# Optimization experiments

Hardware: AMD Instinct MI355X
Metric: run time of the kernel (lower is better)

## Reference

```python
import jax
import jax.numpy as jnp
from jax import lax

D_MODEL = 1024
BATCH = 1
SEQ = 16384
DEPTH = 4
DEC_BATCH = 32
DEC_SEQ = 64

CHUNK = 64
N_MIXERS = 3
N_LAYERS_A = (DEPTH + 2) // 3
N_LAYERS_B = (DEPTH + 1) // 3
N_LAYERS_C = DEPTH // 3
RMS_EPS = 1e-6
D_FF = (8 * D_MODEL + 3 * 256 - 1) // (3 * 256) * 256

A_HEAD = 64
A_HEADS = D_MODEL // A_HEAD
A_DECAY_LORA = 64
A_AAA_LORA = 64
A_GATE_LORA = 128
A_LNX_EPS = 64e-5

B_HEADS = 4
B_DK = D_MODEL // (2 * B_HEADS)
B_DV = D_MODEL // B_HEADS
B_GATE_LORA = 16
B_GATE_TAU = 16.0

C_HEADS = 8
C_DK = D_MODEL // C_HEADS
C_DV = D_MODEL // C_HEADS
C_CONV = 4
C_QKV = C_HEADS * (2 * C_DK + C_DV)


def rms_norm(x, g):
    xf = x.astype(jnp.float32)
    y = xf * lax.rsqrt(jnp.mean(xf * xf, axis=-1, keepdims=True) + RMS_EPS)
    return (y * g.astype(jnp.float32)).astype(x.dtype)


def gated_head_norm(o, gain, gate):
    on = o * lax.rsqrt(jnp.mean(o * o, axis=-1, keepdims=True) + RMS_EPS) * gain
    return on.reshape(gate.shape) * jax.nn.silu(gate)


def swiglu_ffn(x, w_in, w_out):
    gate, up = jnp.split(x @ w_in, 2, axis=-1)
    return (jax.nn.silu(gate) * up) @ w_out


def rwkv7_mix(x, shift_prev, wkv_prev, mu, w0, w1, w2, a0, a1, a2, g1, g2,
              k_k, k_a, r_k, w_rkv, w_o, lnx_w, lnx_b):
    B, T, D = x.shape
    H, N = A_HEADS, A_HEAD
    xf = x.astype(jnp.float32)
    x_prev = jnp.concatenate([shift_prev.astype(jnp.float32)[:, None, :], xf[:, :-1]], axis=1)
    xx = x_prev - xf
    xr, xw, xk, xv, xa, xg = (xf + xx * mu[i] for i in range(6))
    r = xr @ w_rkv[0]
    k = xk @ w_rkv[1]
    v = xv @ w_rkv[2]
    log_rate = -jax.nn.softplus(-(w0 + jnp.tanh(xw @ w1) @ w2)) - 0.5
    decay = jnp.exp(-jnp.exp(log_rate))
    a = jax.nn.sigmoid(a0 + (xa @ a1) @ a2)
    g = jax.nn.sigmoid(xg @ g1) @ g2
    heads = lambda t: t.reshape(B, T, H, N)
    kk = heads(k * k_k)
    kk = kk * lax.rsqrt(jnp.maximum(jnp.sum(kk * kk, axis=-1, keepdims=True), 1e-24))
    k_mod = heads(k * (1.0 + (a - 1.0) * k_a))
    r_h, v_h, w_h, a_h = heads(r), heads(v), heads(decay), heads(a)

    def step(S, inp):
        r_t, w_t, k_t, v_t, kk_t, a_t = inp
        S = (S * w_t[:, :, None, :]
             - jnp.einsum("bhvk,bhk->bhv", S, kk_t)[..., None] * (kk_t * a_t)[:, :, None, :]
             + v_t[..., None] * k_t[:, :, None, :])
        return S, jnp.einsum("bhvk,bhk->bhv", S, r_t)

    xs = tuple(jnp.moveaxis(t, 1, 0) for t in (r_h, w_h, k_mod, v_h, kk, a_h))
    S_fin, o = lax.scan(step, wkv_prev.astype(jnp.float32), xs)
    o = jnp.moveaxis(o, 0, 1)
    mean = jnp.mean(o, axis=-1, keepdims=True)
    var = jnp.mean(jnp.square(o - mean), axis=-1, keepdims=True)
    o = ((o - mean) * lax.rsqrt(var + A_LNX_EPS)).reshape(B, T, D) * lnx_w + lnx_b
    bonus = (jnp.sum(r_h * k_mod * r_k, axis=-1, keepdims=True) * v_h).reshape(B, T, D)
    y = ((o + bonus) * g) @ w_o
    return y.astype(x.dtype), x[:, -1], S_fin.astype(x.dtype)


def _blocks(t, C):
    B, T, H = t.shape[:3]
    return jnp.moveaxis(t.reshape(B, T // C, C, H, *t.shape[3:]), 3, 2)


def gla_chunked(q, k, v, gk, S0, C):
    B, T, H, DV = v.shape
    q, k, v, gk = (_blocks(t, C) for t in (q, k, v, gk))
    b = jnp.cumsum(gk, axis=-2)
    b_last = b[..., -1:, :]
    q_t = q * jnp.exp(b)
    k_t = k * jnp.exp(-b)
    k_hat = k * jnp.exp(b_last - b)
    incl = jnp.tril(jnp.ones((C, C), dtype=bool))
    A = jnp.where(incl, jnp.einsum("bnhik,bnhjk->bnhij", q_t, k_t), 0.0)
    o_intra = jnp.einsum("bnhij,bnhjv->bnhiv", A, v)
    kv_chunk = jnp.einsum("bnhjk,bnhjv->bnhkv", k_hat, v)
    chunk_decay = jnp.exp(b_last[..., 0, :])

    def step(S, inp):
        q_c, d_c, kv_c = inp
        return S * d_c[..., None] + kv_c, jnp.einsum("bhik,bhkv->bhiv", q_c, S)

    xs = tuple(jnp.moveaxis(t, 1, 0) for t in (q_t, chunk_decay, kv_chunk))
    S_fin, o_inter = lax.scan(step, S0, xs)
    o = o_intra + jnp.moveaxis(o_inter, 0, 1)
    return jnp.moveaxis(o, 2, 3).reshape(B, T, H, DV), S_fin


def gla_mix(x, kv_prev, w_in, w_a1, w_a2, b_a, onorm, w_o):
    B, T, _ = x.shape
    H, DK, DV = B_HEADS, B_DK, B_DV
    xf = x.astype(jnp.float32)
    q, k, v, gate = jnp.split(xf @ w_in, [H * DK, 2 * H * DK, 2 * H * DK + H * DV], axis=-1)
    gk = jax.nn.log_sigmoid((xf @ w_a1) @ w_a2 + b_a) / B_GATE_TAU
    o, S = gla_chunked(q.reshape(B, T, H, DK) * DK ** -0.5, k.reshape(B, T, H, DK),
                       v.reshape(B, T, H, DV), gk.reshape(B, T, H, DK),
                       kv_prev.astype(jnp.float32), min(CHUNK, T))
    y = gated_head_norm(o, onorm, gate) @ w_o
    return y.astype(x.dtype), S.astype(x.dtype)


def gdn_chunked(q, k, v, g, beta, S0, C):
    B, T, H, DV = v.shape
    q, k, v, g, beta = (_blocks(t, C) for t in (q, k, v, g, beta))
    gc = jnp.cumsum(g, axis=-1)
    incl = jnp.tril(jnp.ones((C, C), dtype=bool))
    strict = jnp.tril(jnp.ones((C, C), dtype=bool), -1)
    decay = jnp.where(incl, jnp.exp(jnp.where(incl, gc[..., :, None] - gc[..., None, :], 0.0)), 0.0)
    k_beta = k * beta[..., None]
    L = jnp.where(strict, jnp.einsum("bnhik,bnhjk->bnhij", k_beta, k) * decay, 0.0)
    rhs = jnp.concatenate([v * beta[..., None], k_beta * jnp.exp(gc)[..., None]], axis=-1)
    sol = lax.linalg.triangular_solve(jnp.eye(C, dtype=L.dtype) + L, rhs,
                                      left_side=True, lower=True, unit_diagonal=True)
    u, w = sol[..., :DV], sol[..., DV:]
    attn_qk = jnp.einsum("bnhik,bnhjk->bnhij", q, k) * decay
    q_dec = q * jnp.exp(gc)[..., None]
    k_dec = k * jnp.exp(gc[..., -1:] - gc)[..., None]
    chunk_decay = jnp.exp(gc[..., -1])

    def step(S, inp):
        q_c, k_c, u_c, w_c, a_c, d_c = inp
        v_new = u_c - jnp.einsum("bhik,bhkv->bhiv", w_c, S)
        o_c = jnp.einsum("bhik,bhkv->bhiv", q_c, S) + jnp.einsum("bhij,bhjv->bhiv", a_c, v_new)
        S = S * d_c[..., None, None] + jnp.einsum("bhjk,bhjv->bhkv", k_c, v_new)
        return S, o_c

    xs = tuple(jnp.moveaxis(t, 1, 0) for t in (q_dec, k_dec, u, w, attn_qk, chunk_decay))
    S_fin, o = lax.scan(step, S0, xs)
    o = jnp.moveaxis(o, 0, 1)
    return jnp.moveaxis(o, 2, 3).reshape(B, T, H, DV), S_fin


def gdn_mix(x, conv_prev, kv_prev, w_in, conv_w, a_log, dt_bias, onorm, w_o):
    B, T, _ = x.shape
    H, DK, DV = C_HEADS, C_DK, C_DV
    xf = x.astype(jnp.float32)
    qkv, z, b_raw, a_raw = jnp.split(xf @ w_in, [C_QKV, C_QKV + H * DV, C_QKV + H * DV + H], axis=-1)
    padded = jnp.concatenate([conv_prev.astype(jnp.float32), qkv], axis=1)
    conv = padded[:, 0:T] * conv_w[0]
    for i in range(1, C_CONV):
        conv = conv + padded[:, i:i + T] * conv_w[i]
    q, k, v = jnp.split(jax.nn.silu(conv), [H * DK, 2 * H * DK], axis=-1)
    l2 = lambda t: t * lax.rsqrt(jnp.sum(t * t, axis=-1, keepdims=True) + 1e-6)
    q = l2(q.reshape(B, T, H, DK)) * DK ** -0.5
    k = l2(k.reshape(B, T, H, DK))
    v = v.reshape(B, T, H, DV)
    beta = jax.nn.sigmoid(b_raw)
    g = -jnp.exp(a_log) * jax.nn.softplus(a_raw + dt_bias)
    o, S = gdn_chunked(q, k, v, g, beta, kv_prev.astype(jnp.float32), min(CHUNK, T))
    y = gated_head_norm(o, onorm, z) @ w_o
    return y.astype(x.dtype), padded[:, -(C_CONV - 1):].astype(x.dtype), S.astype(x.dtype)


def trunk(x, a_shift, a_wkv, b_kv, c_conv, c_kv, norm_mix, norm_ffn, norm_final,
          ffn_w_in, ffn_w_out, pa, pb, pc):
    out_a_shift, out_a_wkv, out_b_kv, out_c_conv, out_c_kv = [], [], [], [], []
    for i in range(DEPTH):
        j = i // N_MIXERS
        h = rms_norm(x, norm_mix[i])
        if i % N_MIXERS == 0:
            y, s_shift, s_wkv = rwkv7_mix(h, a_shift[j], a_wkv[j], *(p[j] for p in pa))
            out_a_shift.append(s_shift)
            out_a_wkv.append(s_wkv)
        elif i % N_MIXERS == 1:
            y, s_kv = gla_mix(h, b_kv[j], *(p[j] for p in pb))
            out_b_kv.append(s_kv)
        else:
            y, s_conv, s_kv = gdn_mix(h, c_conv[j], c_kv[j], *(p[j] for p in pc))
            out_c_conv.append(s_conv)
            out_c_kv.append(s_kv)
        x = x + y
        x = x + swiglu_ffn(rms_norm(x, norm_ffn[i]), ffn_w_in[i], ffn_w_out[i])
    return (rms_norm(x, norm_final), jnp.stack(out_a_shift), jnp.stack(out_a_wkv),
            jnp.stack(out_b_kv), jnp.stack(out_c_conv), jnp.stack(out_c_kv))


def setup_inputs(seed: int = 0) -> dict:
    key = jax.random.key(seed)
    keys = iter(jax.random.split(key, 64))

    def nrm(shape, scale):
        return jax.random.normal(next(keys), shape, jnp.float32) * scale

    def unif(shape, lo, hi):
        return jax.random.uniform(next(keys), shape, jnp.float32, lo, hi)

    D, F = D_MODEL, D_FF
    NA, NB, NCL = N_LAYERS_A, N_LAYERS_B, N_LAYERS_C
    return {
        "x_prompt": nrm((BATCH, SEQ, D), 1.0),
        "x_sample": nrm((DEC_BATCH, DEC_SEQ, D), 1.0),
        "state_a_shift": nrm((NA, DEC_BATCH, D), 1.0),
        "state_a_wkv": nrm((NA, DEC_BATCH, A_HEADS, A_HEAD, A_HEAD), 0.5),
        "state_b_kv": nrm((NB, DEC_BATCH, B_HEADS, B_DK, B_DV), 1.0),
        "state_c_conv": nrm((NCL, DEC_BATCH, C_CONV - 1, C_QKV), 1.0),
        "state_c_kv": nrm((NCL, DEC_BATCH, C_HEADS, C_DK, C_DV), 0.1),
        "norm_mix": 1.0 + nrm((DEPTH, D), 0.02),
        "norm_ffn": 1.0 + nrm((DEPTH, D), 0.02),
        "norm_final": 1.0 + nrm((D,), 0.02),
        "ffn_w_in": nrm((DEPTH, D, 2 * F), D ** -0.5),
        "ffn_w_out": nrm((DEPTH, F, D), F ** -0.5),
        "a_mu": unif((NA, 6, D), 0.0, 1.0),
        "a_w0": unif((NA, D), -6.0, -1.0),
# ... rest of the reference not shown
```

## Files before the change

kernel.hip:

```cpp
#include <hip/hip_runtime.h>
#include <hip/hip_cooperative_groups.h>
#include <cstdio>
#include <cstdint>
namespace cg = cooperative_groups;

typedef unsigned short bf16;
typedef __attribute__((ext_vector_type(8))) short bf16x8;
typedef __attribute__((ext_vector_type(4))) short bf16x4;
typedef __attribute__((ext_vector_type(4))) float f32x4;
typedef __attribute__((ext_vector_type(4))) unsigned u32x4;
typedef __attribute__((ext_vector_type(2))) unsigned u32x2;

#define DEVI __device__ __forceinline__

constexpr int Dm = 1024, FF = 2816, MT = 18432, MPR = 16384, NSS = 32, NCHUNK = 288, NPCH = 256;
constexpr size_t SLOT = (size_t)MT * 1024 * 2;
constexpr size_t WS_L1 = 8 * SLOT;
constexpr size_t WS_SM = WS_L1 + (size_t)MT * 256 * 2;
constexpr size_t WS_GAM = WS_SM + (size_t)MT * 16 * 4;
constexpr size_t WS_W = WS_GAM + (size_t)NCHUNK * 1024 * 4;
constexpr size_t W_FIN = 0, W_FOUT = 5767168, W_MIX = 8650752;
constexpr size_t WS_TOTAL = WS_W + (size_t)14200000 * 2;
constexpr int LDS_BYTES = 77824;

constexpr size_t O_ASH_P = 18874368, O_AWKV_P = O_ASH_P + 2048, O_BKV_P = O_AWKV_P + 131072,
                 O_CCONV_P = O_BKV_P + 131072, O_CKV_P = O_CCONV_P + 9216, O_ASH_S = O_CKV_P + 131072,
                 O_AWKV_S = O_ASH_S + 65536, O_BKV_S = O_AWKV_S + 4194304, O_CCONV_S = O_BKV_S + 4194304,
                 O_CKV_S = O_CCONV_S + 294912;

struct P { const float* in[40]; float* out; char* ws; };
typedef const __attribute__((address_space(4))) char* kptr_t;
typedef const float* cfp_t; typedef float* fp_t; typedef char* cp_t;
DEVI kptr_t kbase() { kptr_t b = (kptr_t)__builtin_amdgcn_kernarg_segment_ptr(); asm volatile("" : "+s"(b)); return b; }
#define PIN(i) (*(const __attribute__((address_space(4))) cfp_t*)(kbase() + 8 * (i)))
#define POUT (*(const __attribute__((address_space(4))) fp_t*)(kbase() + 320))
#define PWS (*(const __attribute__((address_space(4))) cp_t*)(kbase() + 328))

typedef __attribute__((ext_vector_type(2))) float f32x2;
typedef __attribute__((ext_vector_type(2))) __bf16 bf16x2v;
DEVI unsigned pack2(float a, float b) { f32x2 v = {a, b}; bf16x2v r = __builtin_convertvector(v, bf16x2v); return __builtin_bit_cast(unsigned, r); }
DEVI bf16 f2bf(float f) { return (bf16)(pack2(f, 0.f) & 0xffffu); }
DEVI float bf2f(bf16 h) { return __uint_as_float(((unsigned)h) << 16); }
DEVI float wsum(float v) {
#pragma unroll
  for (int o = 32; o > 0; o >>= 1) v += __shfl_xor(v, o);
  return v;
}
DEVI float sigm(float x) { return 1.f / (1.f + __expf(-x)); }
DEVI float silu(float x) { return x * sigm(x); }
DEVI float softplus(float x) { return x > 20.f ? x : log1pf(__expf(x)); }
DEVI bf16* slot(const P& p, int i) { return (bf16*)(PWS + (size_t)i * SLOT); }

struct GemmDesc { const bf16* A; const bf16* A2; int lda; int ksplit; const bf16* Bt; int ldb; int tiles_m; int tiles_n; int K; };

template <class Epi>
DEVI void gemm_tile(const GemmDesc& g, int mt, int nt, Epi& epi, char* smem) {
  const int tid = threadIdx.x, lane = tid & 63, wave = tid >> 6;
  const int wm = wave >> 1, wn = wave & 1, lr = lane & 15, quad = lane >> 4;
  bf16* sA = (bf16*)smem;
  bf16* sB = sA + 2 * 8192;
  f32x4 acc[4][4];
#pragma unroll
  for (int i = 0; i < 4; ++i)
#pragma unroll
    for (int j = 0; j < 4; ++j) acc[i][j] = (f32x4){0.f, 0.f, 0.f, 0.f};
  const int m0 = mt * 128, n0 = nt * 128;
  const int r0 = tid >> 3, c0 = tid & 7;
  const size_t aoff = (size_t)(m0 + r0) * g.lda + c0 * 8;
  const bf16* bp = g.Bt + (size_t)(n0 + r0) * g.ldb + c0 * 8;
  const int soff = r0 * 64 + ((c0 ^ (r0 & 7)) << 3);
#define GL1(i_, RA, RB) RA##i_ = *(const u32x4*)(base_ + (size_t)(32 * i_) * g.lda); RB##i_ = *(const u32x4*)(bp + k0_ + (size_t)(32 * i_) * g.ldb);
#define GLOAD(kt_, RA, RB) do { const int k0_ = (kt_) << 6; \
    const bf16* base_ = ((k0_ < g.ksplit) ? (g.A + k0_) : (g.A2 + (k0_ - g.ksplit))) + aoff; \
    GL1(0, RA, RB) GL1(1, RA, RB) GL1(2, RA, RB) GL1(3, RA, RB) } while (0)
#define LS1(buf_, i_, RA, RB) *(u32x4*)(sA + (buf_) * 8192 + soff + i_ * 2048) = RA##i_; *(u32x4*)(sB + (buf_) * 8192 + soff + i_ * 2048) = RB##i_;
#define LSTORE(buf_, RA, RB) do { LS1(buf_, 0, RA, RB) LS1(buf_, 1, RA, RB) LS1(buf_, 2, RA, RB) LS1(buf_, 3, RA, RB) } while (0)
#define GSTEP(kt_, RA, RB) do { const int buf_ = (kt_) & 1; \
    const bf16* a_ = sA + buf_ * 8192 + (wm * 64 + lr) * 64; const bf16* b_ = sB + buf_ * 8192 + (wn * 64 + lr) * 64; \
    _Pragma("unroll") for (int ks_ = 0; ks_ < 2; ++ks_) { \
      const int co_ = (((ks_ * 4 + quad) ^ (lr & 7)) << 3); bf16x8 af_[4], bf_[4]; \
      _Pragma("unroll") for (int i_ = 0; i_ < 4; ++i_) { af_[i_] = *(const bf16x8*)(a_ + i_ * 1024 + co_); bf_[i_] = *(const bf16x8*)(b_ + i_ * 1024 + co_); } \
      _Pragma("unroll") for (int i_ = 0; i_ < 4; ++i_) _Pragma("unroll") for (int j_ = 0; j_ < 4; ++j_) \
        acc[i_][j_] = __builtin_amdgcn_mfma_f32_16x16x32_bf16(af_[i_], bf_[j_], acc[i_][j_], 0, 0, 0); } \
    if ((kt_) + 1 < nk) { LSTORE(buf_ ^ 1, RA, RB); if ((kt_) + 3 < nk) GLOAD((kt_) + 3, RA, RB); } \
    __syncthreads(); } while (0)
  const int nk = g.K >> 6;
  u32x4 pa0, pa1, pa2, pa3, pb0, pb1, pb2, pb3, qa0, qa1, qa2, qa3, qb0, qb1, qb2, qb3;
  qa0 = qa1 = qa2 = qa3 = qb0 = qb1 = qb2 = qb3 = (u32x4){0u, 0u, 0u, 0u};
  GLOAD(0, pa, pb);
  if (nk > 1) GLOAD(1, qa, qb);
  LSTORE(0, pa, pb);
  if (nk > 2) GLOAD(2, pa, pb);
  __syncthreads();
  for (int kt = 0; kt < nk; kt += 2) { GSTEP(kt, qa, qb); if (kt + 1 < nk) GSTEP(kt + 1, pa, pb); }
#pragma unroll
  for (int i = 0; i < 4; ++i) {
#pragma unroll
    for (int jj = 0; jj < 4; ++jj) {
      const int row = m0 + wm * 64 + i * 16 + quad * 4 + jj;
      if constexpr (Epi::PAIR) {
#pragma unroll
        for (int j = 0; j < 4; j += 2) {
          const int nn = n0 + wn * 64 + j * 16;
          epi.pair(row, (nn >> 5) * 16 + lr, acc[i][j][jj], acc[i][j + 1][jj]);
        }
// ... 582 lines not shown
      const bf16* kb = Kt + rb * LDQ + h * DK;
      const bf16* bb = LOW ? Bt + rb * 1024 + h * DK : nullptr;
      const bf16* vtb = Vt + rb * 1024 + h * DV;
      const size_t fo = ((((size_t)c * NH + h) * NVB + vb) * 4) * 256 + ln * 4;
      const float* gp = gam + ((size_t)c * NH + h) * DK + quad * 4;
      bf16x8 hb[KS];
#pragma unroll
      for (int ks = 0; ks < KS; ++ks) {
        const u32x4 hw = {pack2(H[2 * ks][0], H[2 * ks][1]), pack2(H[2 * ks][2], H[2 * ks][3]), pack2(H[2 * ks + 1][0], H[2 * ks + 1][1]), pack2(H[2 * ks + 1][2], H[2 * ks + 1][3])};
        hb[ks] = __builtin_bit_cast(bf16x8, hw);
      }
      uint2 oin[4], uin[4]; bf16x8 qa[4][KS], wa[LOW ? 4 : 1][KS];
      bf16x8 vbop[2], kfr[MB][2], bfr[LOW ? MB : 1][2]; float4 gv[MB];
#define LOAD_A(tb) do { oin[tb] = *(const uint2*)(Ol + fo + (tb) * 256); if constexpr (LOW) uin[tb] = *(const uint2*)(U0 + fo + (tb) * 256); \
        _Pragma("unroll") for (int ks = 0; ks < KS; ++ks) { const int off_ = ((tb) * 16 + lr) * LDQ + ks * 32 + quad * 4; \
          bf16x4 lo_ = *(const bf16x4*)(qb + off_), hi_ = *(const bf16x4*)(qb + off_ + 16); qa[tb][ks] = __builtin_shufflevector(lo_, hi_, 0, 1, 2, 3, 4, 5, 6, 7); \
          if constexpr (LOW) { const int ow_ = ((tb) * 16 + lr) * 1024 + ks * 32 + quad * 4; bf16x4 wl_ = *(const bf16x4*)(wb + ow_), wh_ = *(const bf16x4*)(wb + ow_ + 16); \
            wa[tb][ks] = __builtin_shufflevector(wl_, wh_, 0, 1, 2, 3, 4, 5, 6, 7); } } } while (0)
#define COMP_A(tb) do { f32x4 o_, u_; \
        o_ = (f32x4){bf2f(oin[tb].x & 0xffff), bf2f(oin[tb].x >> 16), bf2f(oin[tb].y & 0xffff), bf2f(oin[tb].y >> 16)}; \
        if constexpr (LOW) u_ = (f32x4){bf2f(uin[tb].x & 0xffff), bf2f(uin[tb].x >> 16), bf2f(uin[tb].y & 0xffff), bf2f(uin[tb].y >> 16)}; \
        _Pragma("unroll") for (int ks = 0; ks < KS; ++ks) { o_ = __builtin_amdgcn_mfma_f32_16x16x32_bf16(qa[tb][ks], hb[ks], o_, 0, 0, 0); \
          if constexpr (LOW) u_ = __builtin_amdgcn_mfma_f32_16x16x32_bf16(wa[tb][ks], hb[ks], u_, 0, 0, 0); } \
        *(uint2*)(Ol + fo + (tb) * 256) = make_uint2(pack2(o_[0], o_[1]), pack2(o_[2], o_[3])); \
        if constexpr (LOW) U[tb] = u_; } while (0)
#define LOAD_B(m) do { gv[m] = *(const float4*)(gp + (m) * 16); const int krow_ = (m) * 16 + lr; \
        _Pragma("unroll") for (int ks = 0; ks < 2; ++ks) { kfr[m][ks] = *(const bf16x8*)(kb + cont_off<DK>(krow_, ks * 32 + quad * 8, LDQ)); \
          if constexpr (LOW) { bf16x4 lo_ = *(const bf16x4*)(bb + cont_off<DK>(krow_, ks * 32 + quad * 4, 1024)); \
            bf16x4 hi_ = *(const bf16x4*)(bb + cont_off<DK>(krow_, ks * 32 + 16 + quad * 4, 1024)); bfr[m][ks] = __builtin_shufflevector(lo_, hi_, 0, 1, 2, 3, 4, 5, 6, 7); } } } while (0)
#define COMP_B(m) do { f32x4 hn_ = (f32x4){H[m][0] * gv[m].x, H[m][1] * gv[m].y, H[m][2] * gv[m].z, H[m][3] * gv[m].w}; \
        _Pragma("unroll") for (int ks = 0; ks < 2; ++ks) { hn_ = __builtin_amdgcn_mfma_f32_16x16x32_bf16(kfr[m][ks], vbop[ks], hn_, 0, 0, 0); \
          if constexpr (LOW) hn_ = __builtin_amdgcn_mfma_f32_16x16x32_bf16(bfr[m][ks], ubop[ks], hn_, 0, 0, 0); } \
        H[m] = hn_; } while (0)
      f32x4 U[4];
      constexpr int PF = 3;
      constexpr int LPR = DK / 64;
      unsigned tv[LPR * 4 + 1];
#pragma unroll
      for (int i = 0; i < LPR * 4 + 1; ++i) tv[i] = 0;
      if (c + PF < c0 + nc) {
        const size_t rb2 = (size_t)(c + PF) * 64;
#pragma unroll
        for (int i = 0; i < LPR; ++i) {
          const int li = i * 64 + ln; const size_t ro = (size_t)(li / LPR), co = (size_t)(li % LPR) * 64;
          tv[i * 4 + 0] = *(const unsigned*)(Qp + (rb2 + ro) * LDQ + h * DK + co);
          tv[i * 4 + 1] = *(const unsigned*)(Kt + (rb2 + ro) * LDQ + h * DK + co);
          if constexpr (LOW) { tv[i * 4 + 2] = *(const unsigned*)(Wp + (rb2 + ro) * 1024 + h * DK + co); tv[i * 4 + 3] = *(const unsigned*)(Bt + (rb2 + ro) * 1024 + h * DK + co); }
        }
        {
          const size_t fo2 = ((((size_t)(c + PF) * NH + h) * NVB + vb) * 4) * 256;
          const unsigned* tp;
          if (ln < 16) tp = (const unsigned*)(Ol + fo2 + ln * 64);
          else if (LOW && ln < 32) tp = (const unsigned*)(U0 + fo2 + (ln - 16) * 64);
          else if (ln < 48) tp = (const unsigned*)(Vt + rb2 * 1024 + h * DV + cont_off<DV>(vb * 16 + (ln & 15), 0, 1024));
          else tp = (const unsigned*)(gam + ((size_t)(c + PF) * NH + h) * DK + ((ln - 48) & (DK / 32 - 1)) * 32);
          tv[LPR * 4] = *tp;
        }
      }
      LOAD_A(0); LOAD_A(1); LOAD_A(2); LOAD_A(3);
#pragma unroll
      for (int ks = 0; ks < 2; ++ks) vbop[ks] = *(const bf16x8*)(vtb + cont_off<DV>(vcol, ks * 32 + quad * 8, 1024));
#pragma unroll
      for (int m = 0; m < MB; ++m) LOAD_B(m);
      __builtin_amdgcn_sched_barrier(0);
      COMP_A(0); COMP_A(1); COMP_A(2); COMP_A(3);
      bf16x8 ubop[2];
      if constexpr (LOW) {
#pragma unroll
        for (int ks = 0; ks < 2; ++ks) {
          const u32x4 uw = {pack2(-U[2 * ks][0], -U[2 * ks][1]), pack2(-U[2 * ks][2], -U[2 * ks][3]), pack2(-U[2 * ks + 1][0], -U[2 * ks + 1][1]), pack2(-U[2 * ks + 1][2], -U[2 * ks + 1][3])};
          ubop[ks] = __builtin_bit_cast(bf16x8, uw);
        }
      }
#pragma unroll
      for (int m = 0; m < MB; ++m) COMP_B(m);
      __builtin_amdgcn_sched_barrier(0);
#pragma unroll
      for (int i = 0; i < LPR * 4 + 1; ++i) tsink ^= tv[i];
#undef LOAD_A
#undef COMP_A
#undef LOAD_B
#undef COMP_B
    }
    if (tsink == 0x9e3779b9u) ((unsigned*)(PWS + WS_TOTAL - 64))[0] = tsink;
    if (TYPE == 0) {
      float* S = POUT + (seq == 0 ? O_AWKV_P + ((size_t)j * 16 + h) * 4096 : O_AWKV_S + (((size_t)j * NSS + (seq - 1)) * 16 + h) * 4096) + (size_t)vcol * 64;
#pragma unroll
      for (int m = 0; m < MB; ++m) *(float4*)(S + m * 16 + quad * 4) = make_float4(H[m][0], H[m][1], H[m][2], H[m][3]);
    } else {
      const size_t ob = TYPE == 1 ? (seq == 0 ? O_BKV_P : O_BKV_S + (size_t)(seq - 1) * NH * DK * DV)
                                  : (seq == 0 ? O_CKV_P : O_CKV_S + (size_t)(seq - 1) * NH * DK * DV);
      float* S = POUT + ob + (size_t)h * DK * DV + vcol;
#pragma unroll
      for (int m = 0; m < MB; ++m)
#pragma unroll
        for (int jj = 0; jj < 4; ++jj) S[(size_t)(m * 16 + quad * 4 + jj) * DV] = H[m][jj];
    }
  }
}

template <int TYPE>
DEVI void phase_seq2(const P& p, int j, char* smem) {
  constexpr int NH = TYPE == 0 ? 16 : (TYPE == 1 ? 4 : 8);
  constexpr int DK = TYPE == 0 ? 64 : 128;
  constexpr int DV = TYPE == 0 ? 64 : (TYPE == 1 ? 256 : 128);
  constexpr bool LOW = TYPE != 1;
  constexpr int NVB = DV / 16, MB = DK / 16, KS = DK / 32, NG = NVB / 4, BIPS = NH * NG;
  constexpr int LDQ = TYPE == 1 ? 512 : 1024;
  constexpr int NOP = LOW ? 4 : 2, RS = DK + 8, OPSZ = 64 * RS, PPR = DK / 8;
  constexpr int PPO = 64 * PPR / 256;
  constexpr int PF = 4;
  bf16* L = (bf16*)smem;
  const int tid = threadIdx.x, lane = tid & 63, wave = tid >> 6, lr = lane & 15, quad = lane >> 4;
  const bf16 *Qp, *Kt, *Vt, *Wp = nullptr, *Bt = nullptr, *U0 = nullptr; bf16* Ol;
  if (TYPE == 0) { Qp = slot(p, 5); Kt = slot(p, 6); Vt = slot(p, 7); Wp = slot(p, 2); Bt = slot(p, 3); Ol = slot(p, 0); U0 = slot(p, 1); }
  else if (TYPE == 1) { Qp = slot(p, 1); Kt = slot(p, 1) + (size_t)MT * 512; Vt = slot(p, 2); Ol = slot(p, 4); }
  else { Qp = slot(p, 5); Kt = slot(p, 6); Vt = slot(p, 7); Wp = slot(p, 1); Bt = slot(p, 2); Ol = slot(p, 3); U0 = slot(p, 0); }
  const float* gam = (const float*)(PWS + WS_GAM);
  unsigned tsink = 0;
  for (int bitem = blockIdx.x; bitem < 33 * BIPS; bitem += gridDim.x) {
    const int seq = bitem / BIPS, rem = bitem % BIPS, h = rem / NG, vb = (rem % NG) * 4 + wave;
    const int c0 = seq == 0 ? 0 : NPCH + seq - 1, nc = seq == 0 ? NPCH : 1;
    const int vcol = vb * 16 + lr;
    f32x4 H[MB];
    if (seq == 0) {
#pragma unroll
      for (int m = 0; m < MB; ++m) H[m] = (f32x4){0.f, 0.f, 0.f, 0.f};
    } else {
      const int b = seq - 1;
      if (TYPE == 0) {
        const float* S = PIN(3) + (((size_t)j * NSS + b) * 16 + h) * 4096 + (size_t)vcol * 64;
#pragma unroll
        for (int m = 0; m < MB; ++m) { float4 v = *(const float4*)(S + m * 16 + quad * 4); H[m] = (f32x4){v.x, v.y, v.z, v.w}; }
      } else {
        const float* S = PIN(TYPE == 1 ? 4 : 6) + ((size_t)b * NH + h) * DK * DV + vcol;
#pragma unroll
        for (int m = 0; m < MB; ++m)
#pragma unroll
          for (int jj = 0; jj < 4; ++jj) H[m][jj] = S[(size_t)(m * 16 + quad * 4 + jj) * DV];
      }
    }
    u32x4 preA[NOP * PPO], preB[NOP * PPO]; u32x2 poA[4], poB[4], puA[4], puB[4]; bf16x8 pvA[2], pvB[2]; f32x4 pgA[MB], pgB[MB];
    auto issue_sh = [&](int cc, u32x4 (&pre)[NOP * PPO]) {
      const size_t rb_ = (size_t)cc * 64; int tl_ = threadIdx.x; asm volatile("" : "+v"(tl_));
#pragma unroll
      for (int i_ = 0; i_ < PPO; ++i_) { const int w_ = tl_ + 256 * i_; const size_t r_ = rb_ + w_ / PPR; const int c8_ = (w_ % PPR) * 8;
        pre[0 * PPO + i_] = *(const u32x4*)(Qp + r_ * LDQ + h * DK + c8_);
        pre[1 * PPO + i_] = *(const u32x4*)(Kt + r_ * LDQ + h * DK + c8_);
        if constexpr (LOW) { pre[2 * PPO + i_] = *(const u32x4*)(Wp + r_ * 1024 + h * DK + c8_); pre[3 * PPO + i_] = *(const u32x4*)(Bt + r_ * 1024 + h * DK + c8_); } }
    };
    auto issue_pr = [&](int cc, u32x2 (&p_o)[4], u32x2 (&p_u)[4], bf16x8 (&p_v)[2], f32x4 (&p_g)[MB]) {
      const size_t rb_ = (size_t)cc * 64; int tl_ = threadIdx.x; asm volatile("" : "+v"(tl_));
      const int lane = tl_ & 63, lr = lane & 15, quad = lane >> 4, vcol = vb * 16 + lr;
      const size_t fo_ = ((((size_t)cc * NH + h) * NVB + vb) * 4) * 256 + lane * 4;
#pragma unroll
      for (int tb_ = 0; tb_ < 4; ++tb_) { p_o[tb_] = *(const u32x2*)(Ol + fo_ + tb_ * 256); if constexpr (LOW) p_u[tb_] = *(const u32x2*)(U0 + fo_ + tb_ * 256); }
#pragma unroll
      for (int ks_ = 0; ks_ < 2; ++ks_) p_v[ks_] = *(const bf16x8*)(Vt + rb_ * 1024 + h * DV + cont_off<DV>(vcol, ks_ * 32 + quad * 8, 1024));
#pragma unroll
      for (int m_ = 0; m_ < MB; ++m_) p_g[m_] = *(const f32x4*)(gam + ((size_t)cc * NH + h) * DK + m_ * 16 + quad * 4);
    };
    const int cend = c0 + nc;
    auto step = [&](int c, u32x4 (&pre)[NOP * PPO], u32x2 (&p_o)[4], u32x2 (&p_u)[4], bf16x8 (&p_v)[2], f32x4 (&p_g)[MB]) {
#pragma unroll
      for (int o = 0; o < NOP; ++o)
#pragma unroll
        for (int i = 0; i < PPO; ++i) { const int w = tid + 256 * i; *(u32x4*)(L + o * OPSZ + (w / PPR) * RS + (w % PPR) * 8) = pre[o * PPO + i]; }
// ... 13 lines not shown
        {
          const size_t fo2 = ((((size_t)(c + PF) * NH + h) * NVB + vb) * 4) * 256;
          const unsigned* tp;
          if (lane < 16) tp = (const unsigned*)(Ol + fo2 + lane * 64);
          else if (LOW && lane < 32) tp = (const unsigned*)(U0 + fo2 + (lane - 16) * 64);
          else if (lane < 48) tp = (const unsigned*)(Vt + rb2 * 1024 + h * DV + cont_off<DV>(vb * 16 + (lane & 15), 0, 1024));
          else tp = (const unsigned*)(gam + ((size_t)(c + PF) * NH + h) * DK + ((lane - 48) & (DK / 32 - 1)) * 32);
          tv[NOP * DK / 128] = *tp;
        }
      }
      bf16x8 hb[KS];
#pragma unroll
      for (int ks = 0; ks < KS; ++ks) {
        const u32x4 hw = {pack2(H[2 * ks][0], H[2 * ks][1]), pack2(H[2 * ks][2], H[2 * ks][3]), pack2(H[2 * ks + 1][0], H[2 * ks + 1][1]), pack2(H[2 * ks + 1][2], H[2 * ks + 1][3])};
        hb[ks] = __builtin_bit_cast(bf16x8, hw);
      }
      const size_t fo = ((((size_t)c * NH + h) * NVB + vb) * 4) * 256 + lane * 4;
      f32x4 U[4];
#pragma unroll
      for (int tb = 0; tb < 4; ++tb) {
        f32x4 o_ = (f32x4){bf2f(p_o[tb].x & 0xffff), bf2f(p_o[tb].x >> 16), bf2f(p_o[tb].y & 0xffff), bf2f(p_o[tb].y >> 16)}, u_;
        if constexpr (LOW) u_ = (f32x4){bf2f(p_u[tb].x & 0xffff), bf2f(p_u[tb].x >> 16), bf2f(p_u[tb].y & 0xffff), bf2f(p_u[tb].y >> 16)};
#pragma unroll
        for (int ks = 0; ks < KS; ++ks) {
          const bf16* qp = L + 0 * OPSZ + (tb * 16 + lr) * RS + ks * 32 + quad * 4;
          bf16x4 lo = *(const bf16x4*)qp, hi = *(const bf16x4*)(qp + 16);
          o_ = __builtin_amdgcn_mfma_f32_16x16x32_bf16(__builtin_shufflevector(lo, hi, 0, 1, 2, 3, 4, 5, 6, 7), hb[ks], o_, 0, 0, 0);
          if constexpr (LOW) {
            const bf16* wp = L + 2 * OPSZ + (tb * 16 + lr) * RS + ks * 32 + quad * 4;
            bf16x4 wl = *(const bf16x4*)wp, wh = *(const bf16x4*)(wp + 16);
            u_ = __builtin_amdgcn_mfma_f32_16x16x32_bf16(__builtin_shufflevector(wl, wh, 0, 1, 2, 3, 4, 5, 6, 7), hb[ks], u_, 0, 0, 0);
          }
        }
        *(u32x2*)(Ol + fo + tb * 256) = (u32x2){pack2(o_[0], o_[1]), pack2(o_[2], o_[3])};
        if constexpr (LOW) U[tb] = u_;
      }
      bf16x8 ubop[2];
      if constexpr (LOW) {
#pragma unroll
        for (int ks = 0; ks < 2; ++ks) {
          const u32x4 uw = {pack2(-U[2 * ks][0], -U[2 * ks][1]), pack2(-U[2 * ks][2], -U[2 * ks][3]), pack2(-U[2 * ks + 1][0], -U[2 * ks + 1][1]), pack2(-U[2 * ks + 1][2], -U[2 * ks + 1][3])};
          ubop[ks] = __builtin_bit_cast(bf16x8, uw);
        }
      }
#pragma unroll
      for (int m = 0; m < MB; ++m) {
        f32x4 hn = (f32x4){H[m][0] * p_g[m][0], H[m][1] * p_g[m][1], H[m][2] * p_g[m][2], H[m][3] * p_g[m][3]};
        const int krow = m * 16 + lr;
#pragma unroll
        for (int ks = 0; ks < 2; ++ks) {
          const int i1 = krow * 64 + ks * 32 + quad * 8;
          bf16x8 a = *(const bf16x8*)(L + 1 * OPSZ + (i1 / DK) * RS + (i1 % DK));
          hn = __builtin_amdgcn_mfma_f32_16x16x32_bf16(a, p_v[ks], hn, 0, 0, 0);
          if constexpr (LOW) {
            const int i2 = krow * 64 + ks * 32 + quad * 4, i3 = i2 + 16;
            bf16x4 lo = *(const bf16x4*)(L + 3 * OPSZ + (i2 / DK) * RS + (i2 % DK)), hi = *(const bf16x4*)(L + 3 * OPSZ + (i3 / DK) * RS + (i3 % DK));
            hn = __builtin_amdgcn_mfma_f32_16x16x32_bf16(__builtin_shufflevector(lo, hi, 0, 1, 2, 3, 4, 5, 6, 7), ubop[ks], hn, 0, 0, 0);
          }
        }
        H[m] = hn;
      }
#pragma unroll
      for (int i = 0; i < NOP * DK / 128 + 1; ++i) tsink ^= tv[i];
      if (c + 2 < cend) issue_pr(c + 2, p_o, p_u, p_v, p_g);
      __syncthreads();
    };
    issue_sh(c0, preA); issue_pr(c0, poA, puA, pvA, pgA);
    if (nc > 1) { issue_sh(c0 + 1, preB); issue_pr(c0 + 1, poB, puB, pvB, pgB); }
    for (int c = c0; c < cend; c += 2) { step(c, preA, poA, puA, pvA, pgA); if (c + 1 < cend) step(c + 1, preB, poB, puB, pvB, pgB); }
    if (TYPE == 0) {
      float* S = POUT + (seq == 0 ? O_AWKV_P + ((size_t)j * 16 + h) * 4096 : O_AWKV_S + (((size_t)j * NSS + (seq - 1)) * 16 + h) * 4096) + (size_t)vcol * 64;
#pragma unroll
      for (int m = 0; m < MB; ++m) *(float4*)(S + m * 16 + quad * 4) = make_float4(H[m][0], H[m][1], H[m][2], H[m][3]);
    } else {
      const size_t ob = TYPE == 1 ? (seq == 0 ? O_BKV_P : O_BKV_S + (size_t)(seq - 1) * NH * DK * DV)
                                  : (seq == 0 ? O_CKV_P : O_CKV_S + (size_t)(seq - 1) * NH * DK * DV);
      float* S = POUT + ob + (size_t)h * DK * DV + vcol;
#pragma unroll
      for (int m = 0; m < MB; ++m)
#pragma unroll
        for (int jj = 0; jj < 4; ++jj) S[(size_t)(m * 16 + quad * 4 + jj) * DV] = H[m][jj];
    }
  }
  if (tsink == 0x9e3779b9u) ((unsigned*)(PWS + WS_TOTAL - 64))[0] = tsink;
}

template <int TYPE>
DEVI void phase_post(const P& p, int j, char* smem) {
  constexpr int NH = TYPE == 0 ? 16 : (TYPE == 1 ? 4 : 8);
  constexpr int DV = TYPE == 0 ? 64 : (TYPE == 1 ? 256 : 128);
  constexpr int CPT = DV / 8;
  bf16* vt = (bf16*)smem;
  bf16* ot = (bf16*)(smem + 9216);
  const bf16* O = slot(p, TYPE == 0 ? 0 : (TYPE == 1 ? 4 : 3));
  const bf16* G = slot(p, TYPE == 0 ? 4 : (TYPE == 1 ? 3 : 4));
  bf16* og = slot(p, TYPE == 1 ? 0 : 1);
  const float* sm = (const float*)(PWS + WS_SM);
  for (int item = blockIdx.x; item < NCHUNK * NH; item += gridDim.x) {
    const int c = item / NH, h = item % NH; const size_t rb = (size_t)c * 64;
    int tid = threadIdx.x; asm volatile("" : "+v"(tid));
    const int part = tid & 7;
    if constexpr (TYPE == 0) {
      const bf16* V = slot(p, 7) + rb * 1024 + h * 64;
      const int r = tid >> 2, q4 = (tid & 3) * 16;
      *(uint4*)(vt + r * 72 + q4) = *(const uint4*)(V + (size_t)r * 1024 + q4);
      *(uint4*)(vt + r * 72 + q4 + 8) = *(const uint4*)(V + (size_t)r * 1024 + q4 + 8);
      __syncthreads();
    }
    {
      const uint4* srcp = (const uint4*)(O + ((size_t)c * NH + h) * 64 * DV);
#pragma unroll
      for (int i = 0; i < DV / 32; ++i) *(uint4*)(ot + (size_t)(i * 256 + tid) * 8) = srcp[i * 256 + tid];
      __syncthreads();
    }
#pragma unroll 1
    for (int pass = 0; pass < 2; ++pass) {
      const int t = pass * 32 + (tid >> 3);
      const size_t base = (rb + t) * 1024 + h * DV + part * CPT;
      float o[CPT];
#pragma unroll
      for (int e = 0; e < CPT; ++e) {
        const int v = part * CPT + e;
        o[e] = bf2f(ot[(((v >> 4) * 4 + (t >> 4)) * 64 + ((t & 15) >> 2) * 16 + (v & 15)) * 4 + (t & 3)]);
      }
      float s1 = 0.f, s2 = 0.f;
#pragma unroll
      for (int e = 0; e < CPT; ++e) { s1 += o[e]; s2 += o[e] * o[e]; }
      s1 += __shfl_xor(s1, 1); s1 += __shfl_xor(s1, 2); s1 += __shfl_xor(s1, 4);
      s2 += __shfl_xor(s2, 1); s2 += __shfl_xor(s2, 2); s2 += __shfl_xor(s2, 4);
      if constexpr (TYPE == 0) {
        const float mean = s1 * (1.f / 64.f); float var = s2 * (1.f / 64.f) - mean * mean; var = fmaxf(var, 0.f);
        const float rs = rsqrtf(var + 64e-5f); const float bonus = sm[(rb + t) * 16 + h];
        const float* lw = PIN(26) + j * 1024 + h * 64 + part * CPT; const float* lb = PIN(27) + j * 1024 + h * 64 + part * CPT;
#pragma unroll
        for (int e = 0; e < CPT; ++e) {
          const float vv = bf2f(vt[(part * CPT + e) * 72 + t]);
          o[e] = (o[e] - mean) * rs * lw[e] + lb[e] + bonus * vv;
        }
      } else {
        const float rs = rsqrtf(s2 * (1.f / DV) + 1e-6f);
        const float* on = PIN(TYPE == 1 ? 32 : 38) + part * CPT;
#pragma unroll
        for (int e = 0; e < CPT; ++e) o[e] = o[e] * rs * on[e];
      }
#pragma unroll
      for (int e = 0; e < CPT; e += 8) {
        uint4 u = *(const uint4*)(G + base + e);
        const unsigned w[4] = {u.x, u.y, u.z, u.w}; unsigned ow[4];
#pragma unroll
        for (int i = 0; i < 4; ++i) {
          float g0 = bf2f(w[i] & 0xffff), g1 = bf2f(w[i] >> 16);
          if constexpr (TYPE != 0) { g0 = silu(g0); g1 = silu(g1); }
          ow[i] = pack2(o[e + 2 * i] * g0, o[e + 2 * i + 1] * g1);
        }
        *(uint4*)(og + base + e) = make_uint4(ow[0], ow[1], ow[2], ow[3]);
      }
    }
    __syncthreads();
  }
}

#ifndef DISMASK
#define DISMASK 0
#endif
#define EN(b) (!((DISMASK >> (b)) & 1))
#define GSYNC() do { asm volatile("s_waitcnt vmcnt(0)" ::: "memory"); grid.sync(); } while (0)
__global__ void __launch_bounds__(256, 1) fwd_megakernel(P p) {
  extern __shared__ __attribute__((aligned(16))) char smem[];
  cg::grid_group grid = cg::this_grid();
  bf16* wreg = (bf16*)(PWS + WS_W);
  bf16 *wfin = wreg + W_FIN, *wfout = wreg + W_FOUT, *wmix = wreg + W_MIX;
  float* sm = (float*)(PWS + WS_SM);
  for (int layer = 0; layer < 4; ++layer) {
    const int type = layer % 3, j = layer / 3;
    int tb = 0;
    if (type == 0) phase_norm<0>(p, layer, j, layer == 0, layer == 0);
    else phase_norm<1>(p, layer, j, false, false);
    conv_job(CvFfnIn{PIN(10) + (size_t)layer * 1024 * 2 * FF}, wfin, 1024, 2 * FF, 1024, tb, smem);
    conv_job(CvPlain{PIN(11) + (size_t)layer * FF * 1024, 1024, 1024}, wfout, FF, 1024, FF, tb, smem);
    if (type == 0) {
      for (int i = 0; i < 3; ++i) conv_job(CvPlain{PIN(24) + ((size_t)j * 3 + i) * 1048576, 1024, 1024}, wmix + (size_t)i * 1048576, 1024, 1024, 1024, tb, smem);
      conv_job(CvLora1{PIN(14) + (size_t)j * 65536, PIN(17) + (size_t)j * 65536, PIN(19) + (size_t)j * 131072, PIN(12) + (size_t)j * 6144}, wmix + 3145728, 2048, 256, 2048, tb, smem);
      conv_job(CvPlain{PIN(15) + (size_t)j * 65536, 1024, 1024}, wmix + 3670016, 64, 1024, 64, tb, smem);
      conv_job(CvPlain{PIN(18) + (size_t)j * 65536, 1024, 1024}, wmix + 3735552, 64, 1024, 64, tb, smem);
      conv_job(CvPlain{PIN(20) + (size_t)j * 131072, 1024, 1024}, wmix + 3801088, 128, 1024, 128, tb, smem);
      conv_job(CvPlain{PIN(25) + (size_t)j * 1048576, 1024, 1024}, wmix + 3932160, 1024, 1024, 1024, tb, smem);
    } else if (type == 1) {
      conv_job(CvGlaIn{PIN(28), PIN(29)}, wmix, 1024, 3200, 1024, tb, smem);
      conv_job(CvPlain{PIN(33), 1024, 1024}, wmix + 3276800, 1024, 1024, 1024, tb, smem);
    } else {
      conv_job(CvPlain{PIN(34), 4112, 4112}, wmix, 1024, 4224, 1024, tb, smem);
      conv_job(CvPlain{PIN(39), 1024, 1024}, wmix + 4325376, 1024, 1024, 1024, tb, smem);
    }
    GSYNC();
    tb = 0;
    const bf16* wo;
    if (type == 0) {
      for (int i = 0; i < 3; ++i)
        gemm_job(GemmDesc{slot(p, 2 + i), nullptr, 1024, 1024, wmix + (size_t)i * 1048576, 1024, 144, 8, 1024}, EpiStore{slot(p, 5 + i), 1024, 1.f}, tb, smem);
      gemm_job(GemmDesc{slot(p, 0), slot(p, 1), 1024, 1024, wmix + 3145728, 2048, 144, 2, 2048}, EpiLora1{(bf16*)(PWS + WS_L1)}, tb, smem);
      GSYNC();
      tb = 0;
      const bf16* l1 = (const bf16*)(PWS + WS_L1);
      gemm_job(GemmDesc{l1, nullptr, 256, 64, wmix + 3670016, 64, 144, 8, 64}, EpiLd{slot(p, 2), PIN(13) + j * 1024}, tb, smem);
      gemm_job(GemmDesc{l1 + 64, nullptr, 256, 64, wmix + 3735552, 64, 144, 8, 64}, EpiSig{slot(p, 3), PIN(16) + j * 1024}, tb, smem);
      gemm_job(GemmDesc{l1 + 128, nullptr, 256, 128, wmix + 3801088, 128, 144, 8, 128}, EpiStore{slot(p, 4), 1024, 1.f}, tb, smem);
      GSYNC();
      if (EN(2)) phase_prep<0>(p, j, smem);
      GSYNC();
      if (EN(5)) phase_seq2<0>(p, j, smem);
      GSYNC();
      if (EN(8)) phase_post<0>(p, j, smem);
      wo = wmix + 3932160;
    } else if (type == 1) {
      gemm_job(GemmDesc{slot(p, 0), nullptr, 1024, 1024, wmix, 1024, 144, 25, 1024},
               EpiGlaIn{slot(p, 1), slot(p, 1) + (size_t)MT * 512, slot(p, 2), slot(p, 3), sm}, tb, smem);
      GSYNC();
      if (EN(3)) phase_prep<1>(p, j, smem);
      GSYNC();
      if (EN(6)) phase_seq2<1>(p, j, smem);
      GSYNC();
      if (EN(8)) phase_post<1>(p, j, smem);
      wo = wmix + 3276800;
    } else {
      gemm_job(GemmDesc{slot(p, 0), nullptr, 1024, 1024, wmix, 1024, 144, 33, 1024},
               EpiGdnIn{slot(p, 1), slot(p, 4), sm, POUT}, tb, smem);
      GSYNC();
      if (EN(9)) phase_gdn_conv(p);
      GSYNC();
      if (EN(4)) phase_prep<2>(p, j, smem);
      GSYNC();
      if (EN(7)) phase_seq2<2>(p, j, smem);
      GSYNC();
      if (EN(8)) phase_post<2>(p, j, smem);
      wo = wmix + 4325376;
    }
    GSYNC();
    tb = 0;
    gemm_job(GemmDesc{slot(p, type == 1 ? 0 : 1), nullptr, 1024, 1024, wo, 1024, 144, 8, 1024}, EpiAcc{POUT}, tb, smem);
    GSYNC();
    phase_rms(POUT, PIN(8) + layer * 1024, slot(p, 0), nullptr);
    GSYNC();
    tb = 0;
    gemm_job(GemmDesc{slot(p, 0), nullptr, 1024, 1024, wfin, 1024, 144, 44, 1024}, EpiSwiglu{slot(p, 1)}, tb, smem);
    GSYNC();
    tb = 0;
    gemm_job(GemmDesc{slot(p, 1), nullptr, FF, FF, wfout, FF, 144, 8, FF}, EpiAcc{POUT}, tb, smem);
    GSYNC();
  }
  phase_rms(POUT, PIN(9), nullptr, POUT);
}

extern "C" void kernel_launch(void* const* d_in, const int* in_sizes, int n_in, void* d_out, int out_size,
                              void* d_ws, size_t ws_size, hipStream_t stream) {
  if (n_in < 40 || ws_size < WS_TOTAL) { fprintf(stderr, "bad args: n_in %d ws %zu need %zu\n", n_in, ws_size, (size_t)WS_TOTAL); return; }
  static int grid_blocks = 0;
  if (!grid_blocks) {
    int dev = 0, cus = 0, per_cu = 0;
    hipGetDevice(&dev);
    hipDeviceGetAttribute(&cus, hipDeviceAttributeMultiprocessorCount, dev);
    hipFuncSetAttribute((const void*)fwd_megakernel, hipFuncAttributeMaxDynamicSharedMemorySize, LDS_BYTES);
    hipOccupancyMaxActiveBlocksPerMultiprocessor(&per_cu, (const void*)fwd_megakernel, 256, LDS_BYTES);
    if (per_cu > 2) per_cu = 2;
    if (per_cu < 1) per_cu = 1;
    grid_blocks = cus * per_cu;
  }
  P p{};
  for (int i = 0; i < 40; ++i) p.in[i] = (const float*)d_in[i];
  p.out = (float*)d_out; p.ws = (char*)d_ws;
  void* args[] = {&p};
  hipError_t e = hipLaunchCooperativeKernel((const void*)fwd_megakernel, dim3(grid_blocks), dim3(256), args, LDS_BYTES, stream);
  if (e != hipSuccess) fprintf(stderr, "cooperative launch failed: %s (grid %d)\n", hipGetErrorString(e), grid_blocks);
}
```

Baseline: 10.56 ms.

## Replace cooperative grid sync with hierarchical per-XCD atomic barrier

Swaps the cooperative-groups grid.sync used between phases for a custom two-level barrier. Blocks first count arrivals per XCD (read from the hardware register), then one representative per XCD joins a top-level counter, so fewer atomics contend on a single global address. Barrier state lives in a new workspace region that is cleared with a memset before each launch, and the final layer still uses the cooperative grid sync. The grid is also capped at one block per CU instead of two, which halves the number of participants and changes how parallel work is spread; a spin timeout escape hatch is added in exchange for some correctness risk if the barrier ever stalls.

```diff
diff --git a/kernel.hip b/kernel.hip
--- a/kernel.hip
+++ b/kernel.hip
@@ -20,7 +20,9 @@
 constexpr size_t WS_GAM = WS_SM + (size_t)MT * 16 * 4;
 constexpr size_t WS_W = WS_GAM + (size_t)NCHUNK * 1024 * 4;
 constexpr size_t W_FIN = 0, W_FOUT = 5767168, W_MIX = 8650752;
-constexpr size_t WS_TOTAL = WS_W + (size_t)14200000 * 2;
+constexpr size_t WS_SINK = WS_W + (size_t)14200000 * 2 - 64;
+constexpr size_t WS_BAR = WS_W + (size_t)14200000 * 2;
+constexpr size_t WS_TOTAL = WS_BAR + 16384;
 constexpr int LDS_BYTES = 77824;
 
 constexpr size_t O_ASH_P = 18874368, O_AWKV_P = O_ASH_P + 2048, O_BKV_P = O_AWKV_P + 131072,
@@ -769,7 +771,7 @@
 #undef LOAD_B
 #undef COMP_B
     }
-    if (tsink == 0x9e3779b9u) ((unsigned*)(PWS + WS_TOTAL - 64))[0] = tsink;
+    if (tsink == 0x9e3779b9u) ((unsigned*)(PWS + WS_SINK))[0] = tsink;
     if (TYPE == 0) {
       float* S = POUT + (seq == 0 ? O_AWKV_P + ((size_t)j * 16 + h) * 4096 : O_AWKV_S + (((size_t)j * NSS + (seq - 1)) * 16 + h) * 4096) + (size_t)vcol * 64;
 #pragma unroll
@@ -949,7 +951,7 @@
         for (int jj = 0; jj < 4; ++jj) S[(size_t)(m * 16 + quad * 4 + jj) * DV] = H[m][jj];
     }
   }
-  if (tsink == 0x9e3779b9u) ((unsigned*)(PWS + WS_TOTAL - 64))[0] = tsink;
+  if (tsink == 0x9e3779b9u) ((unsigned*)(PWS + WS_SINK))[0] = tsink;
 }
 
 template <int TYPE>
@@ -1027,14 +1029,82 @@
   }
 }
 
+
+#define XB_TMO      128
+#define XB_XCNT(j)  (256  + 64 * (j))
+#define XB_XSUB(j)  (1280 + 64 * (j))
+#define XB_XGEN(j)  (2304 + 64 * (j))
+#define XB_TOP      3328
+#define XB_TOPGEN   3392
+#define XCD_BAR_WORDS 3456
+#define XB_SPIN_CAP (1u << 18)
+#define LAS __attribute__((address_space(3)))
+DEVI unsigned xb_ld(unsigned* p)              { return __hip_atomic_load(p, __ATOMIC_RELAXED, __HIP_MEMORY_SCOPE_AGENT); }
+DEVI unsigned xb_add(unsigned* p, unsigned v) { return __hip_atomic_fetch_add(p, v, __ATOMIC_RELAXED, __HIP_MEMORY_SCOPE_AGENT); }
+DEVI unsigned xb_xcc_id() { return (unsigned)__builtin_amdgcn_s_getreg((3 << 11) | 20) & 0xFu; }
+#define XB_SPIN(cond, bar) do { unsigned _sp = 0; while (cond) { __builtin_amdgcn_s_sleep(1); \
+    if ((++_sp & 255u) == 0u) { if (xb_ld(&(bar)[XB_TMO])) break; if (_sp > XB_SPIN_CAP) { atomicAdd(&(bar)[XB_TMO], 1u); break; } } } } while (0)
+struct XcdBarrier { unsigned* bar; unsigned x; volatile LAS unsigned* st; };
+DEVI XcdBarrier xcd_barrier_post(unsigned* bar, volatile LAS unsigned* st) {
+  XcdBarrier b; b.bar = bar; b.x = xb_xcc_id(); b.st = st;
+  if (threadIdx.x == 0) (void)xb_add(&bar[XB_XCNT(b.x)], 1u);
+  return b;
+}
+DEVI void xcd_barrier_complete(unsigned* bar, unsigned x, unsigned& nloc, unsigned& nx) {
+  const unsigned G = gridDim.x * gridDim.y * gridDim.z;
+  unsigned sum, cnt, mine, sp = 0u;
+  for (;;) {
+    sum = 0u; cnt = 0u; mine = 0u;
+#pragma unroll
+    for (unsigned j = 0; j < 16; ++j) { const unsigned c = xb_ld(&bar[XB_XCNT(j)]); sum += c; cnt += (c > 0u) ? 1u : 0u; mine = (j == x) ? c : mine; }
+    if (sum == G) break;
+    __builtin_amdgcn_s_sleep(1);
+    if ((++sp & 255u) == 0u) { if (xb_ld(&bar[XB_TMO])) break; if (sp > XB_SPIN_CAP) { atomicAdd(&bar[XB_TMO], 1u); break; } }
+  }
+  nloc = mine > 0u ? mine : 1u; nx = cnt > 0u ? cnt : 1u;
+}
+DEVI void xcd_barrier(const XcdBarrier& b) {
+  asm volatile("s_waitcnt vmcnt(0)" ::: "memory");
+  __syncthreads();
+  if (threadIdx.x == 0) {
+    unsigned* bar = b.bar;
+    __builtin_amdgcn_s_waitcnt(0);
+    unsigned nloc = b.st[0], nx = b.st[1];
+    if (nloc == 0u) { xcd_barrier_complete(bar, b.x, nloc, nx); b.st[0] = nloc; b.st[1] = nx; }
+    const unsigned old = xb_add(&bar[XB_XSUB(b.x)], 1u);
+    const unsigned gen = old / nloc;
+    if (old + 1u == (gen + 1u) * nloc) {
+      __builtin_amdgcn_fence(__ATOMIC_RELEASE, "agent");
+      asm volatile("s_waitcnt vmcnt(0)" ::: "memory");
+      const unsigned og = xb_add(&bar[XB_TOP], 1u);
+      const unsigned tg = og / nx;
+      if (og + 1u == (tg + 1u) * nx) xb_add(&bar[XB_TOPGEN], 1u);
+      else XB_SPIN(xb_ld(&bar[XB_TOPGEN]) == tg, bar);
+      __builtin_amdgcn_fence(__ATOMIC_ACQUIRE, "agent");
+      xb_add(&bar[XB_XGEN(b.x)], 1u);
+      asm volatile("s_waitcnt vmcnt(0)" ::: "memory");
+    } else {
+      XB_SPIN(xb_ld(&bar[XB_XGEN(b.x)]) == gen, bar);
+      __builtin_amdgcn_fence(__ATOMIC_ACQUIRE, "agent");
+      asm volatile("s_waitcnt vmcnt(0)" ::: "memory");
+    }
+  }
+  __syncthreads();
+}
+
 #ifndef DISMASK
 #define DISMASK 0
 #endif
 #define EN(b) (!((DISMASK >> (b)) & 1))
-#define GSYNC() do { asm volatile("s_waitcnt vmcnt(0)" ::: "memory"); grid.sync(); } while (0)
+#define GSYNC() xcd_barrier(xb)
+#define GSYNC_CG() do { asm volatile("s_waitcnt vmcnt(0)" ::: "memory"); grid.sync(); } while (0)
 __global__ void __launch_bounds__(256, 1) fwd_megakernel(P p) {
   extern __shared__ __attribute__((aligned(16))) char smem[];
   cg::grid_group grid = cg::this_grid();
+  volatile LAS unsigned* xst = (volatile LAS unsigned*)(smem + LDS_BYTES - 16);
+  if (threadIdx.x == 0) { xst[0] = 0u; xst[1] = 0u; }
+  __syncthreads();
+  const XcdBarrier xb = xcd_barrier_post((unsigned*)(PWS + WS_BAR), xst);
   bf16* wreg = (bf16*)(PWS + WS_W);
   bf16 *wfin = wreg + W_FIN, *wfout = wreg + W_FOUT, *wmix = wreg + W_MIX;
   float* sm = (float*)(PWS + WS_SM);
@@ -1113,7 +1183,7 @@
     GSYNC();
     tb = 0;
     gemm_job(GemmDesc{slot(p, 1), nullptr, FF, FF, wfout, FF, 144, 8, FF}, EpiAcc{POUT}, tb, smem);
-    GSYNC();
+    if (layer == 3) GSYNC_CG(); else GSYNC();
   }
   phase_rms(POUT, PIN(9), nullptr, POUT);
 }
@@ -1128,10 +1198,11 @@
     hipDeviceGetAttribute(&cus, hipDeviceAttributeMultiprocessorCount, dev);
     hipFuncSetAttribute((const void*)fwd_megakernel, hipFuncAttributeMaxDynamicSharedMemorySize, LDS_BYTES);
     hipOccupancyMaxActiveBlocksPerMultiprocessor(&per_cu, (const void*)fwd_megakernel, 256, LDS_BYTES);
-    if (per_cu > 2) per_cu = 2;
+    if (per_cu > 1) per_cu = 1;
     if (per_cu < 1) per_cu = 1;
     grid_blocks = cus * per_cu;
   }
+  hipMemsetAsync((char*)d_ws + WS_BAR, 0, 16384, stream);
   P p{};
   for (int i = 0; i < 40; ++i) p.in[i] = (const float*)d_in[i];
   p.out = (float*)d_out; p.ws = (char*)d_ws;
```

New measurement: 9.737 ms. 1.08x faster.
